# Kernel tuning notes

Hardware: AMD Instinct MI355X
Metric: run time of the kernel (lower is better)

The kernel has to match this reference:

```python
import math
import jax, jax.numpy as jnp
from jax import lax
import numpy as np

D_MODEL = 1024
BATCH = 8
SEQ = 4096
DEPTH = 4

MIX_HALF = D_MODEL // 2
HEAD_DIM = 64
ROT_DIMS = HEAD_DIM // 4
ROPE_THETA = 500000.0
GLA_DK = 64
GLA_DV = 128
N_GLA_HEADS = MIX_HALF // GLA_DV
GLA_GATE_RANK = 16
GLA_GATE_NORMALIZER = 16.0
GLA_CHUNK = 64
N_SWA_HEADS = MIX_HALF // HEAD_DIM
N_SWA_KV_HEADS = 2
WINDOW = 128
N_DIFF_HEADS = MIX_HALF // (2 * HEAD_DIM)
Q_BLOCK = 128
HGRN_EXPAND = 128
N_HGRN_HEADS = MIX_HALF // HGRN_EXPAND
HGRN_DV = MIX_HALF // N_HGRN_HEADS
HGRN_CHUNK = 64
D_FF = 2816
CONV_WIDTH = 3
N_EVEN = (DEPTH + 1) // 2
N_ODD = DEPTH // 2
EVEN_SPLITS = (N_GLA_HEADS * GLA_DK, N_GLA_HEADS * GLA_DK, N_GLA_HEADS * GLA_DV, N_GLA_HEADS * GLA_DV,
               GLA_GATE_RANK, N_SWA_HEADS * HEAD_DIM, N_SWA_KV_HEADS * HEAD_DIM, N_SWA_KV_HEADS * HEAD_DIM)
ODD_SPLITS = (N_DIFF_HEADS * 2 * HEAD_DIM, N_DIFF_HEADS * 2 * HEAD_DIM, N_DIFF_HEADS * 2 * HEAD_DIM,
              N_HGRN_HEADS * HGRN_EXPAND, N_HGRN_HEADS * HGRN_EXPAND, N_HGRN_HEADS * HGRN_DV, N_HGRN_HEADS * HGRN_DV)


F32 = jnp.float32


def rms_norm(x, w, eps=1e-6):
    x32 = x.astype(F32)
    y = x32 * lax.rsqrt(jnp.mean(x32 * x32, axis=-1, keepdims=True) + eps)
    return (y * w.astype(F32)).astype(x.dtype)


def split_cols(t, sizes):
    idx = np.cumsum(np.array(sizes))[:-1].tolist()
    return jnp.split(t, idx, axis=-1)


def rope_tables(positions):
    inv_freq = ROPE_THETA ** (-jnp.arange(0, ROT_DIMS, 2, dtype=F32) / ROT_DIMS)
    ang = positions.astype(F32)[..., None] * inv_freq
    return jnp.cos(ang), jnp.sin(ang)


def apply_partial_rope(x, cos, sin):
    half = ROT_DIMS // 2
    shape = cos.shape[:2] + (1,) * (x.ndim - 3) + (half,)
    cs = cos.reshape(shape).astype(x.dtype)
    sn = sin.reshape(shape).astype(x.dtype)
    x1 = x[..., :half]
    x2 = x[..., half:ROT_DIMS]
    return jnp.concatenate([x1 * cs - x2 * sn, x2 * cs + x1 * sn, x[..., ROT_DIMS:]], axis=-1)


def gated_linear_chunked(q, k, v, log_g, chunk):
    bsz, seq, nh, dk = q.shape
    dv = v.shape[-1]
    n = seq // chunk

    def to_chunks(t):
        return t.reshape(bsz, n, chunk, nh, t.shape[-1]).transpose(1, 0, 3, 2, 4)

    qc, kc, vc = to_chunks(q), to_chunks(k), to_chunks(v)
    gc = to_chunks(log_g.astype(F32))
    causal = jnp.tril(jnp.ones((chunk, chunk), dtype=bool))[:, :, None]

    def step(state, inp):
        qb, kb, vb, gb = inp
        qb, kb, vb = qb.astype(F32), kb.astype(F32), vb.astype(F32)
        bcum = lax.cumsum(gb, axis=2)
        diff = bcum[:, :, :, None, :] - bcum[:, :, None, :, :]
        decay = jnp.exp(jnp.where(causal, diff, -jnp.inf))
        scores = jnp.einsum('bhik,bhjk,bhijk->bhij', qb, kb, decay)
        intra = jnp.einsum('bhij,bhjv->bhiv', scores, vb)
        inter = jnp.einsum('bhik,bhkv->bhiv', qb * jnp.exp(bcum), state)
        total = bcum[:, :, -1, :]
        state = state * jnp.exp(total)[..., None] + jnp.einsum(
            'bhjk,bhjv->bhkv', kb * jnp.exp(total[:, :, None, :] - bcum), vb)
        return state, intra + inter

    state0 = jnp.zeros((bsz, nh, dk, dv), F32)
    _, out = lax.scan(step, state0, (qc, kc, vc, gc))
    return out.transpose(1, 0, 3, 2, 4).reshape(bsz, seq, nh, dv).astype(v.dtype)


def sliding_window_sink_attention(q, k, v, sinks):
    bsz, seq, hq, d = q.shape
    hkv = k.shape[2]
    grp = hq // hkv
    nb = seq // WINDOW
    qb = q.reshape(bsz, nb, WINDOW, hkv, grp, d)

    def with_prev(t):
        tb = t.reshape(bsz, nb, WINDOW, hkv, d)
        prev = jnp.concatenate([jnp.zeros_like(tb[:, :1]), tb[:, :-1]], axis=1)
        return jnp.concatenate([prev, tb], axis=2)

    kk, vv = with_prev(k), with_prev(v)
    s = jnp.einsum('bnqhgd,bnkhd->bnhgqk', qb, kk).astype(F32) * (d ** -0.5)
    qi = jnp.arange(WINDOW)[:, None] + WINDOW
    kj = jnp.arange(2 * WINDOW)[None, :]
    rel = qi - kj
    band = (rel >= 0) & (rel < WINDOW)
    blk = jnp.arange(nb)[:, None, None]
    mask = band[None] & ((blk > 0) | (kj >= WINDOW)[None])
    s = jnp.where(mask[None, :, None, None], s, -jnp.inf)
    sink = sinks.astype(F32).reshape(1, 1, hkv, grp, 1, 1)
    m = jnp.maximum(jnp.max(s, axis=-1, keepdims=True), sink)
    p = jnp.exp(s - m)
    p = p / (jnp.sum(p, axis=-1, keepdims=True) + jnp.exp(sink - m))
    o = jnp.einsum('bnhgqk,bnkhd->bnqhgd', p.astype(v.dtype), vv)
    return o.reshape(bsz, seq, hq, d)


def differential_attention(q, k, v, lam):
    bsz, seq, nh, _, d = q.shape
    nb = seq // Q_BLOCK
    qblocks = q.reshape(bsz, nb, Q_BLOCK, nh, 2, d).transpose(1, 0, 2, 3, 4, 5)
    kpos = jnp.arange(seq)
    scale = d ** -0.5

    def one_block(args):
        qb, n = args
        s = jnp.einsum('bqhmd,bkhmd->bhmqk', qb, k).astype(F32) * scale
        qpos = n * Q_BLOCK + jnp.arange(Q_BLOCK)
        s = jnp.where(kpos[None, :] <= qpos[:, None], s, -jnp.inf)
        p = jax.nn.softmax(s, axis=-1)
        a = p[:, :, 0] - lam * p[:, :, 1]
        return jnp.einsum('bhqk,bkhe->bqhe', a.astype(v.dtype), v)

    out = lax.map(one_block, (qblocks, jnp.arange(nb)))
    return out.transpose(1, 0, 2, 3, 4).reshape(bsz, seq, nh, v.shape[-1])


def even_mixer(h, w_in, gla_gate_w, gla_gate_b, gla_norm_w, swa_sinks, w_out, cos, sin):
    bsz, seq, _ = h.shape
    gq, gk, gv, gr, glr, sq, sk, sv = split_cols(h @ w_in, EVEN_SPLITS)
    gq = gq.reshape(bsz, seq, N_GLA_HEADS, GLA_DK) * (GLA_DK ** -0.5)
    gk = gk.reshape(bsz, seq, N_GLA_HEADS, GLA_DK)
    gv = gv.reshape(bsz, seq, N_GLA_HEADS, GLA_DV)
    log_a = jax.nn.log_sigmoid((glr @ gla_gate_w + gla_gate_b).astype(F32)) / GLA_GATE_NORMALIZER
    log_a = log_a.reshape(bsz, seq, N_GLA_HEADS, GLA_DK)
    o_gla = gated_linear_chunked(gq, gk, gv, log_a, GLA_CHUNK)
    o_gla = rms_norm(o_gla, gla_norm_w).reshape(bsz, seq, -1) * jax.nn.silu(gr)
    sq = apply_partial_rope(sq.reshape(bsz, seq, N_SWA_HEADS, HEAD_DIM), cos, sin)
    sk = apply_partial_rope(sk.reshape(bsz, seq, N_SWA_KV_HEADS, HEAD_DIM), cos, sin)
    sv = sv.reshape(bsz, seq, N_SWA_KV_HEADS, HEAD_DIM)
    o_swa = sliding_window_sink_attention(sq, sk, sv, swa_sinks).reshape(bsz, seq, -1)
    return jnp.concatenate([o_gla, o_swa], axis=-1) @ w_out


def odd_mixer(h, w_in, diff_lambda, diff_norm_w, lb, hgrn_norm_w, w_out, cos, sin, lam_init):
    bsz, seq, _ = h.shape
    dq, dk, dv, hq, hf, hi, hg = split_cols(h @ w_in, ODD_SPLITS)
    dq = apply_partial_rope(dq.reshape(bsz, seq, N_DIFF_HEADS, 2, HEAD_DIM), cos, sin)
    dk = apply_partial_rope(dk.reshape(bsz, seq, N_DIFF_HEADS, 2, HEAD_DIM), cos, sin)
    dv = dv.reshape(bsz, seq, N_DIFF_HEADS, 2 * HEAD_DIM)
    lv = diff_lambda.astype(F32)
    lam = jnp.exp(jnp.sum(lv[0] * lv[1])) - jnp.exp(jnp.sum(lv[2] * lv[3])) + lam_init
    o_diff = differential_attention(dq, dk, dv, lam)
    o_diff = rms_norm(o_diff, diff_norm_w).reshape(bsz, seq, -1) * (1.0 - lam_init)
    hq = (jax.nn.silu(hq) * (HGRN_EXPAND ** -0.5)).reshape(bsz, seq, N_HGRN_HEADS, HGRN_EXPAND)
    z = hf.astype(F32)
    log_f = jnp.logaddexp(jnp.log(lb), jnp.log1p(-lb) + jax.nn.log_sigmoid(z))
    k_in = (1.0 - lb) * jax.nn.sigmoid(-z)
    log_f = log_f.reshape(bsz, seq, N_HGRN_HEADS, HGRN_EXPAND)
    k_in = k_in.reshape(bsz, seq, N_HGRN_HEADS, HGRN_EXPAND)
    hi = hi.reshape(bsz, seq, N_HGRN_HEADS, HGRN_DV)
    o_h = gated_linear_chunked(hq, k_in, hi, log_f, HGRN_CHUNK)
    o_h = rms_norm(o_h, hgrn_norm_w).reshape(bsz, seq, -1) * jax.nn.silu(hg)
    return jnp.concatenate([o_diff, o_h], axis=-1) @ w_out


def conv_ffn(h, w_in, conv_w, conv_b, w_out):
    a, u = jnp.split(h @ w_in, 2, axis=-1)
    ap = jnp.pad(a, ((0, 0), (CONV_WIDTH - 1, 0), (0, 0)))
    a = ap[:, :-2] * conv_w[0] + ap[:, 1:-1] * conv_w[1] + ap[:, 2:] * conv_w[2] + conv_b
    return (jax.nn.silu(a) * u) @ w_out


def setup_inputs(seed: int = 0) -> dict:
    key = jax.random.key(seed)
    ks = jax.random.split(key, 32)

    def nrm(k, shape, s):
        return jax.random.normal(k, shape, F32) * s

    offsets = jax.random.randint(ks[2], (BATCH, 1), 0, 4096, dtype=jnp.int32)
    return {
        'x': nrm(ks[0], (BATCH, SEQ, D_MODEL), 1.0),
        'c': nrm(ks[1], (BATCH, D_MODEL), 1.0),
        'positions': offsets + jnp.arange(SEQ, dtype=jnp.int32)[None, :],
        'mod_w': nrm(ks[3], (DEPTH, D_MODEL, 6 * D_MODEL), 0.5 * D_MODEL ** -0.5),
        'mod_b': nrm(ks[4], (DEPTH, 6 * D_MODEL), 0.01),
        'norm_mix_w': 1.0 + nrm(ks[5], (DEPTH, D_MODEL), 0.02),
        'norm_ffn_w': 1.0 + nrm(ks[6], (DEPTH, D_MODEL), 0.02),
        'ev_w_in': nrm(ks[7], (N_EVEN, D_MODEL, sum(EVEN_SPLITS)), D_MODEL ** -0.5),
        'gla_gate_w': nrm(ks[8], (N_EVEN, GLA_GATE_RANK, N_GLA_HEADS * GLA_DK), GLA_GATE_RANK ** -0.5),
        'gla_gate_b': nrm(ks[9], (N_EVEN, N_GLA_HEADS * GLA_DK), 0.01),
        'gla_norm_w': 1.0 + nrm(ks[10], (N_EVEN, GLA_DV), 0.02),
        'swa_sinks': nrm(ks[11], (N_EVEN, N_SWA_HEADS), 1.0),
        'ev_w_out': nrm(ks[12], (N_EVEN, D_MODEL, D_MODEL), D_MODEL ** -0.5),
        'od_w_in': nrm(ks[13], (N_ODD, D_MODEL, sum(ODD_SPLITS)), D_MODEL ** -0.5),
        'diff_lambda': nrm(ks[14], (N_ODD, 4, HEAD_DIM), 0.1),
        'diff_norm_w': 1.0 + nrm(ks[15], (N_ODD, 2 * HEAD_DIM), 0.02),
        'hgrn_lb_logits': nrm(ks[16], (N_ODD, N_HGRN_HEADS * HGRN_EXPAND), 1.0),
        'hgrn_norm_w': 1.0 + nrm(ks[17], (N_ODD, HGRN_DV), 0.02),
        'od_w_out': nrm(ks[18], (N_ODD, D_MODEL, D_MODEL), D_MODEL ** -0.5),
        'ffn_w_in': nrm(ks[19], (DEPTH, D_MODEL, 2 * D_FF), D_MODEL ** -0.5),
        'ffn_conv_w': nrm(ks[20], (DEPTH, CONV_WIDTH, D_FF), CONV_WIDTH ** -0.5),
        'ffn_conv_b': nrm(ks[21], (DEPTH, D_FF), 0.01),
        'ffn_w_out': nrm(ks[22], (DEPTH, D_FF, D_MODEL), D_FF ** -0.5),
        'final_norm_w': 1.0 + nrm(ks[23], (D_MODEL,), 0.02),
    }


def reference(x, c, positions, mod_w, mod_b, norm_mix_w, norm_ffn_w, ev_w_in, gla_gate_w, gla_gate_b,
              gla_norm_w, swa_sinks, ev_w_out, od_w_in, diff_lambda, diff_norm_w, hgrn_lb_logits,
              hgrn_norm_w, od_w_out, ffn_w_in, ffn_conv_w, ffn_conv_b, ffn_w_out, final_norm_w):
    cos, sin = rope_tables(positions)
# ... rest of the reference not shown
```

## Files before the change

### kernel.hip

```cpp
#include <hip/hip_runtime.h>
#include <hip/hip_cooperative_groups.h>
#include <hip/hip_bf16.h>
#include <cstdio>
#include <cstdint>
#include <cmath>
__device__ __forceinline__ int otid_() { int t = threadIdx.x; asm volatile("" : "+v"(t)); return t; }
namespace pg8 {
#define PG8_LAS __attribute__((address_space(3)))
typedef unsigned short bf16_t;
typedef short bf16x8 __attribute__((ext_vector_type(8)));
typedef float f32x4 __attribute__((ext_vector_type(4)));
typedef unsigned u32x4 __attribute__((ext_vector_type(4)));
constexpr int BM = 256, BK = 64, HALF = 128, HTB = HALF * BK * 2  , STAGE_BYTES = 8 * HTB, NXCD = 8, WGM = 8;

__host__ __device__ __forceinline__ int lds_byte(int r, int c) { const int st = (r >> 4) * 2 + (c >> 5), rr = r & 15, cc = c & 31, ob = rr * 64 + cc * 2; return st * 1024 + (ob ^ (((ob >> 9) & 1) << 5)); }
__host__ __device__ __forceinline__ void stage_rc(int b, int& R, int& C) { const int st = b / 1024, sb = b % 1024, swz = sb ^ (((sb >> 9) & 1) << 5); R = (st >> 1) * 16 + swz / 64; C = (st & 1) * 32 + (swz % 64) / 2; }
__host__ __device__ __forceinline__ int perm32(int rho) { const int n = rho >> 4, i = rho & 15; return 8 * (i >> 2) + 4 * n + (i & 3); }

struct Unit { int pm, pn; };
struct Gemm { const bf16_t* A; const bf16_t* Bt; int M, N, K; };

struct StaticOrder {
    int nM, nN, nwg, G, c;
    __host__ __device__ void init(int M, int N, int G_, int c_) { nM = M / BM; nN = N / BM; nwg = nM * nN; G = G_; c = c_; }
// ... 303 lines not shown
  #define CMASK(P0,P1,t) do{int jb_=(t)-(NT-4); if(jb_>=0)cmask(P0,P1,jb_,qrel,hi);}while(0)
  #define ENDW(tt) do{ if((tt)+3<NT){WAIT_BAR(2);} else if((tt)+2<NT){WAIT_BAR(1);} else {WAIT_BAR(0);} }while(0)
  for(;t+1<NT;t+=2){
    STEP(pB0,pB1,pA0,pA1,t,(t+3<NT),(t+1<NT),(t+1<NT));       ENDW(t);   RESC(); ROT();
    STEP(pA0,pA1,pB0,pB1,t+1,(t+4<NT),(t+2<NT),(t+2<NT));     ENDW(t+1); RESC(); ROT();
  }
  STEP(pB0,pB1,pA0,pA1,NT-1,false,false,false); RESC();
  { float sacc=pB0[0]+pB0[1]; _Pragma("unroll") for(int r=2;r<16;++r)sacc+=pB0[r]; _Pragma("unroll") for(int r=0;r<16;++r)sacc+=pB1[r]; l_reg+=sacc;
    pw0=(u32x4){PKW(pB0,0),PKW(pB0,2),PKW(pB0,4),PKW(pB0,6)};pw1=(u32x4){PKW(pB0,8),PKW(pB0,10),PKW(pB0,12),PKW(pB0,14)};pw2=(u32x4){PKW(pB1,0),PKW(pB1,2),PKW(pB1,4),PKW(pB1,6)};pw3=(u32x4){PKW(pB1,8),PKW(pB1,10),PKW(pB1,12),PKW(pB1,14)};
    SBAR(); pv(o,vb0+sl_cur,PAF(0),PAF(1),PAF(2),PAF(3)); }
  #undef PKW
  #undef PAF
  #undef VFR
  #undef PIN
  #undef MX3
  #undef GAPA
  #undef GAPB
  #undef EX
  #undef VRD
  #undef KRD
  #undef STEP
  #undef ENDW
  {auto rr=__builtin_amdgcn_permlane32_swap(__float_as_uint(l_reg),__float_as_uint(l_reg),false,false);l_reg=__uint_as_float(rr[0])+__uint_as_float(rr[1]);}
  if(hi==0)wsf[32+r32]=l_reg;asm volatile("s_waitcnt lgkmcnt(0)":::"memory");
  float rli[16];
  #pragma unroll
  for(int r=0;r<16;++r)rli[r]=__builtin_amdgcn_rcpf(wsf[32+crow(r,hi)]);
  bf16*Ow=O+(rowbase+q0+wid*QBLK)*PITO;
  { bf16*stg=(bf16*)(shm+LDS_OST)+wid*2048;
    #pragma unroll
    for(int r=0;r<16;++r){const int orow=crow(r,hi);
      #pragma unroll
      for(int d0=0;d0<2;++d0)stg[orow*64+d0*32+r32]=__float2bfloat16(o[d0][r]*rli[r]);}
    asm volatile("s_waitcnt lgkmcnt(0)":::"memory");
    #pragma unroll
    for(int i=0;i<4;++i){const int row=i*8+(lane>>3),ch=lane&7; const u32x4 v=*(const u32x4*)(stg+row*64+ch*8); ATTN_STORE16(Ow+(long)row*PITO+ch*8,v);} }
  asm volatile("s_waitcnt lgkmcnt(0)\n\ts_barrier":::"memory");
  #undef DMA_K
  #undef DMA_V
  #undef CMASK
  #undef START
  #undef RESC
  #undef ROT
}
constexpr int ATTN_LDS_BYTES=LDS_BYTES;
#undef SBAR
#undef WAIT_BAR
}

namespace cg = cooperative_groups;
typedef unsigned short bf16_t;
typedef float f32x4 __attribute__((ext_vector_type(4)));
typedef float f32x16 __attribute__((ext_vector_type(16)));
typedef unsigned u32x4 __attribute__((ext_vector_type(4)));
typedef unsigned u32x2 __attribute__((ext_vector_type(2)));
typedef short bf16x8 __attribute__((ext_vector_type(8)));
#define LAS3 __attribute__((address_space(3)))

constexpr int T_ = 32768, DM_ = 1024, SEQ_ = 4096, DFF_ = 2816;
constexpr int NTHR = 512;
constexpr int LDS_BYTES = 147456;
constexpr size_t MiB_ = 1u << 20;
constexpr size_t WS_MOD = 0, WS_COS = 1 * MiB_, WS_SIN = 2 * MiB_, WS_BAR = 3 * MiB_;
constexpr size_t WS_WIN = 4 * MiB_, WS_WOUT = 11 * MiB_, WS_FIN = 13 * MiB_, WS_FOUT = 24 * MiB_;
constexpr size_t WS_A = 32 * MiB_, WS_X2 = 96 * MiB_, WS_ST = 160 * MiB_, WS_TOT = 224 * MiB_, WS_R1 = 226 * MiB_, WS_END = 450 * MiB_;
constexpr size_t WS_HP = WS_ST, WS_HU = WS_ST + 12 * MiB_, WS_HA = WS_ST + 24 * MiB_;
constexpr float LOG2E_ = 1.4426950408889634f;
constexpr float QSCALE_ = 0.125f * 1.4426950408889634f;

struct Params {
    const float* x; const float* c; const int* positions; const float* mod_w; const float* mod_b; const float* norm_mix_w; const float* norm_ffn_w;
    const float* ev_w_in; const float* gla_gate_w; const float* gla_gate_b; const float* gla_norm_w; const float* swa_sinks; const float* ev_w_out;
    const float* od_w_in; const float* diff_lambda; const float* diff_norm_w; const float* hgrn_lb_logits; const float* hgrn_norm_w; const float* od_w_out;
    const float* ffn_w_in; const float* ffn_conv_w; const float* ffn_conv_b; const float* ffn_w_out; const float* final_norm_w;
    float* out; unsigned char* ws; unsigned long long pad[6];
};

__device__ __forceinline__ unsigned pk2(float lo, float hi) {
    typedef float f32x2_t __attribute__((ext_vector_type(2))); typedef __bf16 bf16x2_t __attribute__((ext_vector_type(2)));
    f32x2_t v = {lo, hi}; bf16x2_t b = __builtin_convertvector(v, bf16x2_t); return __builtin_bit_cast(unsigned, b);
}
__device__ __forceinline__ float bflo(unsigned u) { return __uint_as_float(u << 16); }
__device__ __forceinline__ float bfhi(unsigned u) { return __uint_as_float(u & 0xffff0000u); }
__device__ __forceinline__ float sigmoidf_(float x) { return 1.f / (1.f + __expf(-x)); }
__device__ __forceinline__ float siluf_(float x) { return x / (1.f + __expf(-x)); }
__device__ __forceinline__ float wave_sum(float v) {
#pragma unroll
    for (int o = 1; o < 64; o <<= 1) v += __shfl_xor(v, o);
    return v;
}
__device__ __forceinline__ int crow_(int r, int hi) { return (r & 3) + 8 * (r >> 2) + 4 * hi; }

namespace pg8 {
struct EpiProj {
    static constexpr bool PERM = true, AFTER_DRAIN = false;
    bf16_t* O; int ldc; unsigned ropemask; unsigned scalemask; float scale; const float* cs; const float* sn;
    __device__ __forceinline__ void operator()(const f32x4 (&acc)[2][2][4][2], const Unit& u, int wr, int wc, int fr, int fq) const {
        const int row0 = u.pm * BM + wr * 64 + fr; const int col0 = u.pn * BM + wc * 32 + 8 * fq;
#pragma unroll
        for (int bj = 0; bj < 2; ++bj) {
            const int grp = u.pn * 2 + bj;
            const bool rope = ((ropemask >> grp) & 1u) && ((wc & 1) == 0);
            const float sc = ((scalemask >> grp) & 1u) ? scale : 1.f;
#pragma unroll
            for (int ai = 0; ai < 2; ++ai)
#pragma unroll
                for (int m = 0; m < 4; ++m) {
                    const int row = row0 + ai * HALF + m * 16;
                    f32x4 v0 = acc[ai][bj][m][0], v1 = acc[ai][bj][m][1];
                    if (rope) {
                        const f32x4 c0 = *(const f32x4*)(cs + (size_t)row * 8), c1 = *(const f32x4*)(cs + (size_t)row * 8 + 4);
                        const f32x4 s0 = *(const f32x4*)(sn + (size_t)row * 8), s1 = *(const f32x4*)(sn + (size_t)row * 8 + 4);
                        const float sg = (fq == 0) ? -1.f : 1.f;
#pragma unroll
                        for (int e = 0; e < 4; ++e) {
                            const float p0 = __shfl_xor(v0[e], 16), p1 = __shfl_xor(v1[e], 16);
                            const float r0 = v0[e] * c0[e] + sg * p0 * s0[e], r1 = v1[e] * c1[e] + sg * p1 * s1[e];
                            if (fq < 2) { v0[e] = r0; v1[e] = r1; }
                        }
                    }
                    v0 = v0 * sc; v1 = v1 * sc;
                    u32x4 w; w.x = pk2(v0[0], v0[1]); w.y = pk2(v0[2], v0[3]); w.z = pk2(v1[0], v1[1]); w.w = pk2(v1[2], v1[3]);
                    *(u32x4*)(O + (size_t)row * ldc + col0 + bj * HALF) = w;
                    asm volatile("" ::: "memory");
                }
        }
    }
};
struct EpiRes {
    static constexpr bool PERM = false, AFTER_DRAIN = false;
    const float* xin; float* xout; const float* gate;
    __device__ __forceinline__ void operator()(const f32x4 (&acc)[2][2][4][2], const Unit& u, int wr, int wc, int fr, int fq) const {
        const int col0 = u.pn * BM + wc * 32 + 4 * fq;
#pragma unroll
        for (int ai = 0; ai < 2; ++ai)
#pragma unroll
            for (int m = 0; m < 4; ++m) {
                const int row = u.pm * BM + ai * HALF + wr * 64 + m * 16 + fr;
                const float* g = gate + (size_t)(row >> 12) * 6144;
                const size_t off = (size_t)row * 1024 + col0;
#pragma unroll
                for (int bj = 0; bj < 2; ++bj)
#pragma unroll
                    for (int n = 0; n < 2; ++n) {
                        const int cc = bj * HALF + n * 16;
                        const f32x4 g4 = *(const f32x4*)(g + col0 + cc);
                        const f32x4 x4 = *(const f32x4*)(xin + off + cc);
                        *(f32x4*)(xout + off + cc) = x4 + g4 * acc[ai][bj][m][n];
                    }
                asm volatile("" ::: "memory");
            }
    }
};
struct EpiFfn {
    static constexpr bool PERM = true, AFTER_DRAIN = false;
    bf16_t* G; float* HP; float* HU; float* HA; const float* cw; const float* cb;
    __device__ __forceinline__ void operator()(const f32x4 (&acc)[2][2][4][2], const Unit& u, int wr, int wc, int fr, int fq) const {
        const int ch0 = u.pn * 128 + wc * 32 + 8 * fq;
        f32x4 w0[2], w1[2], w2[2], bb[2];
#pragma unroll
        for (int n = 0; n < 2; ++n) { w0[n] = *(const f32x4*)(cw + ch0 + 4 * n); w1[n] = *(const f32x4*)(cw + DFF_ + ch0 + 4 * n); w2[n] = *(const f32x4*)(cw + 2 * DFF_ + ch0 + 4 * n); bb[n] = *(const f32x4*)(cb + ch0 + 4 * n); }
        const int lane = fr + 16 * fq;
        const int src1 = (lane & ~15) | ((fr + 15) & 15), src2 = (lane & ~15) | ((fr + 14) & 15);
#pragma unroll
        for (int ai = 0; ai < 2; ++ai) {
            const int seg = u.pm * 4 + ai * 2 + wr;
#pragma unroll
            for (int m = 0; m < 4; ++m) {
// ... 219 lines not shown
    const bf16_t* proj = (const bf16_t*)(p.ws + WS_R1); bf16_t* A = (bf16_t*)(p.ws + WS_A);
    bf16_t* Ks = (bf16_t*)C.lds;
    bf16_t* Vt = (bf16_t*)(C.lds + 27648);
    const int tid = C.tid, lane = C.lane, wid = C.wave, r32 = lane & 31, hi = lane >> 5;
    const float* sinks = p.swa_sinks + (l >> 1) * 8;
    for (int u = blockIdx.x; u < 1024; u += gridDim.x) {
        const int b = u >> 7, kvh = (u >> 6) & 1, qb = u & 63, q0 = qb * 64; const size_t rowbase = (size_t)b * SEQ_;
        for (int c = tid; c < 1536; c += NTHR) {
            const int kk = c >> 3, ch = c & 7, pl = q0 - 128 + kk;
            u32x4 kv = (u32x4){0u, 0u, 0u, 0u}, vv = (u32x4){0u, 0u, 0u, 0u};
            if (pl >= 0) { const bf16_t* src = proj + (rowbase + pl) * 2560 + 2304 + kvh * 64 + ch * 8; kv = *(const u32x4*)src; vv = *(const u32x4*)(src + 128); }
            *(u32x4*)(Ks + kk * 72 + ch * 8) = kv;
            bf16_t* vd = Vt + (ch * 8) * 200 + kk;
            vd[0] = (bf16_t)(vv.x & 0xffffu); vd[200] = (bf16_t)(vv.x >> 16); vd[400] = (bf16_t)(vv.y & 0xffffu); vd[600] = (bf16_t)(vv.y >> 16);
            vd[800] = (bf16_t)(vv.z & 0xffffu); vd[1000] = (bf16_t)(vv.z >> 16); vd[1200] = (bf16_t)(vv.w & 0xffffu); vd[1400] = (bf16_t)(vv.w >> 16);
        }
        __syncthreads();
        const int g = wid >> 1, qh = kvh * 4 + g, qhalf = wid & 1, pq = q0 + 32 * qhalf + r32;
        const bf16_t* qsrc = proj + (rowbase + pq) * 2560 + 1792 + qh * 64;
        bf16x8 qr[4];
#pragma unroll
        for (int d0 = 0; d0 < 4; ++d0) qr[d0] = *(const bf16x8*)(qsrc + d0 * 16 + hi * 8);
        f32x16 s[5];
#pragma unroll
        for (int t = 0; t < 5; ++t) {
            f32x16 a = {};
#pragma unroll
            for (int d0 = 0; d0 < 4; ++d0) {
                const bf16x8 kf = *(const bf16x8*)(Ks + (32 * (qhalf + t) + r32) * 72 + d0 * 16 + hi * 8);
                a = __builtin_amdgcn_mfma_f32_32x32x16_bf16(kf, qr[d0], a, 0, 0, 0);
            }
            s[t] = a;
        }
        const float sink2 = sinks[qh] * LOG2E_;
        float mx = sink2;
#pragma unroll
        for (int t = 0; t < 5; ++t)
#pragma unroll
            for (int r = 0; r < 16; ++r) {
                const int pk = q0 - 128 + 32 * (qhalf + t) + crow_(r, hi);
                const bool valid = (pk >= 0) && (pk <= pq) && (pq - pk < 128);
                const float v = valid ? s[t][r] : -INFINITY; s[t][r] = v; mx = fmaxf(mx, v);
            }
        mx = fmaxf(mx, __shfl_xor(mx, 32));
        float sum = 0.f;
#pragma unroll
        for (int t = 0; t < 5; ++t)
#pragma unroll
            for (int r = 0; r < 16; ++r) { const float e = __builtin_amdgcn_exp2f(s[t][r] - mx); s[t][r] = e; sum += e; }
        sum += __shfl_xor(sum, 32);
        sum += __builtin_amdgcn_exp2f(sink2 - mx);
        const float inv = 1.f / sum;
        f32x16 o[2]; o[0] = f32x16{}; o[1] = f32x16{};
#pragma unroll
        for (int t = 0; t < 5; ++t)
#pragma unroll
            for (int ss = 0; ss < 2; ++ss) {
                u32x4 pw; pw.x = pk2(s[t][8 * ss + 0], s[t][8 * ss + 1]); pw.y = pk2(s[t][8 * ss + 2], s[t][8 * ss + 3]); pw.z = pk2(s[t][8 * ss + 4], s[t][8 * ss + 5]); pw.w = pk2(s[t][8 * ss + 6], s[t][8 * ss + 7]);
                const bf16x8 pf = __builtin_bit_cast(bf16x8, pw);
#pragma unroll
                for (int dt = 0; dt < 2; ++dt) {
                    const bf16_t* vp = Vt + (32 * dt + r32) * 200 + 32 * (qhalf + t) + 16 * ss + 4 * hi;
                    const u32x2 lo = *(const u32x2*)vp, h2 = *(const u32x2*)(vp + 8);
                    u32x4 vw; vw.x = lo.x; vw.y = lo.y; vw.z = h2.x; vw.w = h2.y;
                    o[dt] = __builtin_amdgcn_mfma_f32_32x32x16_bf16(__builtin_bit_cast(bf16x8, vw), pf, o[dt], 0, 0, 0);
                }
            }
        bf16_t* orow = A + (rowbase + pq) * 1024 + 512 + qh * 64;
#pragma unroll
        for (int dt = 0; dt < 2; ++dt)
#pragma unroll
            for (int g4 = 0; g4 < 4; ++g4) {
                u32x2 q; q.x = pk2(o[dt][4 * g4] * inv, o[dt][4 * g4 + 1] * inv); q.y = pk2(o[dt][4 * g4 + 2] * inv, o[dt][4 * g4 + 3] * inv);
                *(u32x2*)(orow + 32 * dt + 8 * g4 + 4 * hi) = q;
            }
        __syncthreads();
    }
}

template <int MODE> struct LaCfg {
    static constexpr int DK = MODE ? 128 : 64, LQ = DK + 8, LG = DK + 4, PITCH = MODE ? 3584 : 2560, NG = DK / 8;
    static constexpr int QCOL = MODE ? 1536 : 0, KCOL = MODE ? 0 : 256, ZCOL = MODE ? 2048 : 512, VCOL = MODE ? 2560 : 768, GCOL = MODE ? 3072 : 1280, OCOL = MODE ? 512 : 0;
    static constexpr int O_QB = 0, O_KB = O_QB + 64 * LQ * 2, O_GF = O_KB + 64 * LQ * 2, O_VT = O_GF + 64 * LG * 4, O_SC = O_VT + 128 * 72 * 2, O_QE = O_SC + 64 * 72 * 2,
                         O_KT = O_QE + 64 * LQ * 2  , O_SEG = O_KT + DK * 72 * 2, O_RED = O_SEG + 8 * 128 * 4, O_END = O_RED + 8 * 64 * 4;
    static_assert(O_END <= LDS_BYTES, "LA LDS map");
};
__device__ __forceinline__ void unpack8(const u32x4 w, float (&f)[8]) { f[0] = bflo(w.x); f[1] = bfhi(w.x); f[2] = bflo(w.y); f[3] = bfhi(w.y); f[4] = bflo(w.z); f[5] = bfhi(w.z); f[6] = bflo(w.w); f[7] = bfhi(w.w); }
__device__ __forceinline__ u32x4 pack8(const float (&f)[8]) { u32x4 w; w.x = pk2(f[0], f[1]); w.y = pk2(f[2], f[3]); w.z = pk2(f[4], f[5]); w.w = pk2(f[6], f[7]); return w; }
__device__ __forceinline__ void ld8f(const float* p, float (&f)[8]) { const f32x4 a = *(const f32x4*)p, b = *(const f32x4*)(p + 4); f[0] = a[0]; f[1] = a[1]; f[2] = a[2]; f[3] = a[3]; f[4] = b[0]; f[5] = b[1]; f[6] = b[2]; f[7] = b[3]; }

template <int MODE, bool NEEDQ> __device__ __forceinline__ void la_load(const Ctx& C, int l, int b, int h, int c, bf16_t* Qb, bf16_t* Kb, float* Gf, bf16_t* Vt) {
    typedef LaCfg<MODE> Cf; const Params& p = C.p; const int j = l >> 1;
    const bf16_t* proj = (const bf16_t*)(p.ws + WS_R1);
    const size_t row0 = (size_t)b * SEQ_ + (size_t)c * 64;
    constexpr int NG = Cf::NG;
    for (int u = C.tid; u < 64 * NG; u += NTHR) {
        const int r = u / NG, kk = (u % NG) * 8;
        const bf16_t* rp = proj + (row0 + r) * Cf::PITCH + h * Cf::DK + kk;
        float z[8], kv[8], lg[8];
        unpack8(*(const u32x4*)(rp + Cf::ZCOL), z);
        if (MODE == 0) {
            unpack8(*(const u32x4*)(rp + Cf::KCOL), kv);
            const float* gb = p.gla_gate_b + j * 256 + h * 64 + kk;
#pragma unroll
            for (int e = 0; e < 8; ++e) { const float x = z[e] + gb[e]; lg[e] = (fminf(x, 0.f) * LOG2E_ - __log2f(1.f + __expf(-fabsf(x)))) * (1.f / 16.f); }
        } else {
            const float* lg0 = p.hgrn_lb_logits + h * 128 + kk;
#pragma unroll
            for (int e = 0; e < 8; ++e) {
                const float lb = (j == 0) ? 0.f : sigmoidf_(lg0[512 + e] - lg0[e]);
                const float sg = 1.f / (1.f + __expf(-z[e])), sgn = 1.f / (1.f + __expf(z[e]));
                lg[e] = __log2f(lb + (1.f - lb) * sg); kv[e] = (1.f - lb) * sgn;
            }
        }
        *(u32x4*)(Kb + r * Cf::LQ + kk) = pack8(kv);
        float* gd = Gf + r * Cf::LG + kk;
        *(f32x4*)gd = (f32x4){lg[0], lg[1], lg[2], lg[3]}; *(f32x4*)(gd + 4) = (f32x4){lg[4], lg[5], lg[6], lg[7]};
        if (NEEDQ) {
            float q[8]; unpack8(*(const u32x4*)(rp + Cf::QCOL), q);
#pragma unroll
            for (int e = 0; e < 8; ++e) q[e] = MODE ? siluf_(q[e]) * 0.08838834764831845f : q[e] * 0.125f;
            *(u32x4*)(Qb + r * Cf::LQ + kk) = pack8(q);
        }
    }
    for (int u = C.tid; u < 64 * 16; u += NTHR) {
        const int r = u >> 4, g8 = u & 15;
        const u32x4 w = *(const u32x4*)(proj + (row0 + r) * Cf::PITCH + Cf::VCOL + h * 128 + g8 * 8);
        bf16_t* vd = Vt + (g8 * 8) * 72 + r;
        vd[0] = (bf16_t)(w.x & 0xffffu); vd[72] = (bf16_t)(w.x >> 16); vd[144] = (bf16_t)(w.y & 0xffffu); vd[216] = (bf16_t)(w.y >> 16);
        vd[288] = (bf16_t)(w.z & 0xffffu); vd[360] = (bf16_t)(w.z >> 16); vd[432] = (bf16_t)(w.w & 0xffffu); vd[504] = (bf16_t)(w.w >> 16);
    }
}
template <int MODE> __device__ __forceinline__ void la_cumsum(const Ctx& C, float* Gf, float* segs) {
    typedef LaCfg<MODE> Cf; constexpr int DK = Cf::DK, NSEG = NTHR / DK, RPS = 64 / NSEG;
    const int k = C.tid % DK, seg = C.tid / DK;
    float v[RPS];
#pragma unroll
    for (int i = 0; i < RPS; ++i) v[i] = Gf[(seg * RPS + i) * Cf::LG + k];
#pragma unroll
    for (int i = 1; i < RPS; ++i) v[i] += v[i - 1];
    segs[seg * DK + k] = v[RPS - 1];
    __syncthreads();
    float off = 0.f;
#pragma unroll
    for (int s = 0; s < NSEG; ++s) { const float t = segs[s * DK + k]; off += (s < seg) ? t : 0.f; }
#pragma unroll
    for (int i = 0; i < RPS; ++i) Gf[(seg * RPS + i) * Cf::LG + k] = v[i] + off;
}

template <int MODE> __device__ __forceinline__ void phase_la_p1(const Ctx& C, int l) {
    typedef LaCfg<MODE> Cf; const Params& p = C.p; constexpr int DK = Cf::DK, LQ = Cf::LQ, LG = Cf::LG, NG = Cf::NG;
    bf16_t* Kb = (bf16_t*)(C.lds + Cf::O_KB); float* Gf = (float*)(C.lds + Cf::O_GF); bf16_t* Vt = (bf16_t*)(C.lds + Cf::O_VT);
    bf16_t* KhT = (bf16_t*)(C.lds + Cf::O_KT); float* segs = (float*)(C.lds + Cf::O_SEG);
    bf16_t* ST = (bf16_t*)(p.ws + WS_ST); float* TOT = (float*)(p.ws + WS_TOT);
    const int r16 = C.lane & 15, g = C.lane >> 4, w = C.wave;
    for (int it = blockIdx.x; it < 2048; it += gridDim.x) {
        const int bh = it >> 6, c = it & 63, b = bh >> 2, h = bh & 3;
        la_load<MODE, false>(C, l, b, h, c, nullptr, Kb, Gf, Vt);
        __syncthreads();
        la_cumsum<MODE>(C, Gf, segs);
        __syncthreads();
        for (int u = C.tid; u < 64 * NG; u += NTHR) {
            const int r = u / NG, kk = (u % NG) * 8;
            float kv[8], gj[8], gt[8];
            unpack8(*(const u32x4*)(Kb + r * LQ + kk), kv); ld8f(Gf + r * LG + kk, gj); ld8f(Gf + 63 * LG + kk, gt);
            bf16_t* kd = KhT + kk * 72 + r;
#pragma unroll
            for (int e = 0; e < 8; e += 2) { const unsigned pw = pk2(kv[e] * __builtin_amdgcn_exp2f(gt[e] - gj[e]), kv[e + 1] * __builtin_amdgcn_exp2f(gt[e + 1] - gj[e + 1]));
                kd[e * 72] = (bf16_t)(pw & 0xffffu); kd[(e + 1) * 72] = (bf16_t)(pw >> 16); }
        }
        if (C.tid < DK) TOT[(size_t)it * 128 + C.tid] = Gf[63 * LG + C.tid];
        __syncthreads();
        {
            const bf16x8 b0 = *(const bf16x8*)(Vt + (16 * w + r16) * 72 + 8 * g), b1 = *(const bf16x8*)(Vt + (16 * w + r16) * 72 + 32 + 8 * g);
            bf16_t* so = ST + (size_t)it * DK * 128 + (size_t)(16 * w + r16) * DK + 4 * g;
#pragma unroll
            for (int mt = 0; mt < DK / 16; ++mt) {
                const bf16x8 a0 = *(const bf16x8*)(KhT + (16 * mt + r16) * 72 + 8 * g), a1 = *(const bf16x8*)(KhT + (16 * mt + r16) * 72 + 32 + 8 * g);
                f32x4 acc = (f32x4){0.f, 0.f, 0.f, 0.f};
                acc = __builtin_amdgcn_mfma_f32_16x16x32_bf16(a0, b0, acc, 0, 0, 0);
                acc = __builtin_amdgcn_mfma_f32_16x16x32_bf16(a1, b1, acc, 0, 0, 0);
                u32x2 q; q.x = pk2(acc[0], acc[1]); q.y = pk2(acc[2], acc[3]);
                *(u32x2*)(so + 16 * mt) = q;
            }
        }
        __syncthreads();
    }
}

template <int MODE> __device__ __forceinline__ void phase_la_p2(const Ctx& C) {
    typedef LaCfg<MODE> Cf; const Params& p = C.p; constexpr int DK = Cf::DK, NG = Cf::NG;
    bf16_t* ST = (bf16_t*)(p.ws + WS_ST); const float* TOT = (const float*)(p.ws + WS_TOT);
    for (int u = blockIdx.x * NTHR + C.tid; u < 32 * 128 * NG; u += gridDim.x * NTHR) {
        const int k8 = u % NG, v = (u / NG) & 127, bh = u / (NG * 128);
        float S[8];
#pragma unroll
        for (int e = 0; e < 8; ++e) S[e] = 0.f;
        bf16_t* base = ST + (size_t)bh * 64 * DK * 128 + (size_t)v * DK + k8 * 8;
        const float* tb = TOT + (size_t)bh * 64 * 128 + k8 * 8;
#pragma unroll 4
        for (int c = 0; c < 64; ++c) {
            u32x4* ptr = (u32x4*)(base + (size_t)c * DK * 128);
            float kvv[8], dc[8]; unpack8(*ptr, kvv); ld8f(tb + c * 128, dc);
            *ptr = pack8(S);
#pragma unroll
            for (int e = 0; e < 8; ++e) S[e] = S[e] * __builtin_amdgcn_exp2f(dc[e]) + kvv[e];
        }
    }
}

template <int MODE> __device__ __forceinline__ void phase_la_p3(const Ctx& C, int l) {
    typedef LaCfg<MODE> Cf; const Params& p = C.p; constexpr int DK = Cf::DK, LQ = Cf::LQ, LG = Cf::LG, NG = Cf::NG, NKS = DK / 32;
    bf16_t* Qb = (bf16_t*)(C.lds + Cf::O_QB); bf16_t* Kb = (bf16_t*)(C.lds + Cf::O_KB); float* Gf = (float*)(C.lds + Cf::O_GF); bf16_t* Vt = (bf16_t*)(C.lds + Cf::O_VT);
    bf16_t* Sc = (bf16_t*)(C.lds + Cf::O_SC); bf16_t* Qe = (bf16_t*)(C.lds + Cf::O_QE); float* segs = (float*)(C.lds + Cf::O_SEG); float* red = (float*)(C.lds + Cf::O_RED);
    const bf16_t* ST = (const bf16_t*)(p.ws + WS_ST); const bf16_t* proj = (const bf16_t*)(p.ws + WS_R1); bf16_t* A = (bf16_t*)(p.ws + WS_A);
    const float* nw = (MODE ? p.hgrn_norm_w : p.gla_norm_w) + (l >> 1) * 128;
    const int r16 = C.lane & 15, g = C.lane >> 4, w = C.wave;
    const f32x4 nw4 = *(const f32x4*)(nw + 16 * w + 4 * g);
    for (int it = blockIdx.x; it < 2048; it += gridDim.x) {
        const int bh = it >> 6, c = it & 63, b = bh >> 2, h = bh & 3;
        bf16x8 sfr[NKS];
        { const bf16_t* sp = ST + (size_t)it * DK * 128 + (size_t)(16 * w + r16) * DK + 8 * g;
#pragma unroll
          for (int ks = 0; ks < NKS; ++ks) sfr[ks] = *(const bf16x8*)(sp + 32 * ks); }
        la_load<MODE, true>(C, l, b, h, c, Qb, Kb, Gf, Vt);
        for (int u = C.tid; u < 64 * 72 / 8; u += NTHR) *(u32x4*)(Sc + u * 8) = (u32x4){0u, 0u, 0u, 0u};
        __syncthreads();
        la_cumsum<MODE>(C, Gf, segs);
        __syncthreads();
        for (int t = w; t < 10; t += 8) {
            const int I = (t >= 6) ? 3 : (t >= 3) ? 2 : (t >= 1) ? 1 : 0, J = t - I * (I + 1) / 2;
            f32x4 acc = (f32x4){0.f, 0.f, 0.f, 0.f};
#pragma unroll
            for (int ks = 0; ks < NKS; ++ks) {
                const int kc = 32 * ks + 8 * g;
                float gref[8], gj[8], gi[8], kv[8], qv[8];
                ld8f(Gf + (16 * J + 15) * LG + kc, gref); ld8f(Gf + (16 * J + r16) * LG + kc, gj); ld8f(Gf + (16 * I + r16) * LG + kc, gi);
                unpack8(*(const u32x4*)(Kb + (16 * J + r16) * LQ + kc), kv); unpack8(*(const u32x4*)(Qb + (16 * I + r16) * LQ + kc), qv);
#pragma unroll
                for (int e = 0; e < 8; ++e) { kv[e] *= __builtin_amdgcn_exp2f(gref[e] - gj[e]); qv[e] *= __builtin_amdgcn_exp2f(gi[e] - gref[e]); }
                acc = __builtin_amdgcn_mfma_f32_16x16x32_bf16(__builtin_bit_cast(bf16x8, pack8(kv)), __builtin_bit_cast(bf16x8, pack8(qv)), acc, 0, 0, 0);
            }
            if (I == J) {
#pragma unroll
                for (int e = 0; e < 4; ++e) if (4 * g + e > r16) acc[e] = 0.f;
            }
            u32x2 q; q.x = pk2(acc[0], acc[1]); q.y = pk2(acc[2], acc[3]);
            *(u32x2*)(Sc + (16 * I + r16) * 72 + 16 * J + 4 * g) = q;
        }
        for (int u = C.tid; u < 64 * NG; u += NTHR) {
            const int r = u / NG, kk = (u % NG) * 8;
            float qv[8], gi[8]; unpack8(*(const u32x4*)(Qb + r * LQ + kk), qv); ld8f(Gf + r * LG + kk, gi);
#pragma unroll
            for (int e = 0; e < 8; ++e) qv[e] *= __builtin_amdgcn_exp2f(gi[e]);
            *(u32x4*)(Qe + r * LQ + kk) = pack8(qv);
        }
        __syncthreads();
        f32x4 o[4];
        {
            const bf16x8 v0 = *(const bf16x8*)(Vt + (16 * w + r16) * 72 + 8 * g), v1 = *(const bf16x8*)(Vt + (16 * w + r16) * 72 + 32 + 8 * g);
#pragma unroll
            for (int nt = 0; nt < 4; ++nt) {
                f32x4 acc = (f32x4){0.f, 0.f, 0.f, 0.f};
                acc = __builtin_amdgcn_mfma_f32_16x16x32_bf16(v0, *(const bf16x8*)(Sc + (16 * nt + r16) * 72 + 8 * g), acc, 0, 0, 0);
                if (nt >= 2) acc = __builtin_amdgcn_mfma_f32_16x16x32_bf16(v1, *(const bf16x8*)(Sc + (16 * nt + r16) * 72 + 32 + 8 * g), acc, 0, 0, 0);
#pragma unroll
                for (int ks = 0; ks < NKS; ++ks) acc = __builtin_amdgcn_mfma_f32_16x16x32_bf16(sfr[ks], *(const bf16x8*)(Qe + (16 * nt + r16) * LQ + 32 * ks + 8 * g), acc, 0, 0, 0);
                o[nt] = acc;
                float ss = acc[0] * acc[0] + acc[1] * acc[1] + acc[2] * acc[2] + acc[3] * acc[3];
                ss += __shfl_xor(ss, 16); ss += __shfl_xor(ss, 32);
                if (g == 0) red[w * 64 + 16 * nt + r16] = ss;
            }
        }
        __syncthreads();
#pragma unroll
        for (int nt = 0; nt < 4; ++nt) {
            float tot = 0.f;
#pragma unroll
            for (int ww = 0; ww < 8; ++ww) tot += red[ww * 64 + 16 * nt + r16];
            const float rs = rsqrtf(tot * (1.f / 128.f) + 1e-6f);
            const size_t row = (size_t)b * SEQ_ + (size_t)c * 64 + 16 * nt + r16;
            const u32x2 gw = *(const u32x2*)(proj + row * Cf::PITCH + Cf::GCOL + h * 128 + 16 * w + 4 * g);
            u32x2 q; q.x = pk2(o[nt][0] * rs * nw4[0] * siluf_(bflo(gw.x)), o[nt][1] * rs * nw4[1] * siluf_(bfhi(gw.x)));
            q.y = pk2(o[nt][2] * rs * nw4[2] * siluf_(bflo(gw.y)), o[nt][3] * rs * nw4[3] * siluf_(bfhi(gw.y)));
            *(u32x2*)(A + row * 1024 + Cf::OCOL + h * 128 + 16 * w + 4 * g) = q;
        }
        __syncthreads();
    }
}


#define LAS __attribute__((address_space(3)))
#define XB_TMO      128
#define XB_XCNT(j)  (256  + 64 * (j))
#define XB_XSUB(j)  (1280 + 64 * (j))
#define XB_XGEN(j)  (2304 + 64 * (j))
#define XB_TOP      3328
#define XB_TOPGEN   3392
#define XCD_BAR_WORDS 3456
#define XB_SPIN_CAP (1u << 18)

__device__ __forceinline__ unsigned xb_ld(unsigned* p)              { return __hip_atomic_load(p, __ATOMIC_RELAXED, __HIP_MEMORY_SCOPE_AGENT); }
__device__ __forceinline__ unsigned xb_add(unsigned* p, unsigned v) { return __hip_atomic_fetch_add(p, v, __ATOMIC_RELAXED, __HIP_MEMORY_SCOPE_AGENT); }
__device__ __forceinline__ unsigned xb_xcc_id() { return (unsigned)__builtin_amdgcn_s_getreg((3 << 11) | 20) & 0xFu; }
#define XB_SPIN(cond, bar) do { unsigned _sp = 0; while (cond) { __builtin_amdgcn_s_sleep(1); \
    if ((++_sp & 255u) == 0u) { if (xb_ld(&(bar)[XB_TMO])) break; if (_sp > XB_SPIN_CAP) { atomicAdd(&(bar)[XB_TMO], 1u); break; } } } } while (0)

struct XcdBarrier {
// ... 236 lines not shown
```

Measured before the change: 6.235 ms.

## Prefetch next linear-attention chunk into registers and cache per-head gate params

Splits the linear-attention chunk load into a global fetch into registers and a later LDS store, and issues the fetch for the next chunk while the current one is being computed. This hides global-memory latency behind compute. Per-head gate bias and HGRN lower-bound sigmoids are now computed once per head into a small LDS area instead of once per element. Sigmoid and SiLU use a hardware reciprocal, and the HGRN gate reuses exp(-z) with clamping, at the cost of extra register pressure from the prefetch buffers.

Measured after the change: 5.906 ms. -5.3%, faster.

```diff
diff --git a/kernel.hip b/kernel.hip
--- a/kernel.hip
+++ b/kernel.hip
@@ -409,8 +409,8 @@
 }
 __device__ __forceinline__ float bflo(unsigned u) { return __uint_as_float(u << 16); }
 __device__ __forceinline__ float bfhi(unsigned u) { return __uint_as_float(u & 0xffff0000u); }
-__device__ __forceinline__ float sigmoidf_(float x) { return 1.f / (1.f + __expf(-x)); }
-__device__ __forceinline__ float siluf_(float x) { return x / (1.f + __expf(-x)); }
+__device__ __forceinline__ float sigmoidf_(float x) { return __builtin_amdgcn_rcpf(1.f + __expf(-x)); }
+__device__ __forceinline__ float siluf_(float x) { return x * __builtin_amdgcn_rcpf(1.f + __expf(-x)); }
 __device__ __forceinline__ float wave_sum(float v) {
 #pragma unroll
     for (int o = 1; o < 64; o <<= 1) v += __shfl_xor(v, o);
@@ -796,53 +796,73 @@
     static constexpr int DK = MODE ? 128 : 64, LQ = DK + 8, LG = DK + 4, PITCH = MODE ? 3584 : 2560, NG = DK / 8;
     static constexpr int QCOL = MODE ? 1536 : 0, KCOL = MODE ? 0 : 256, ZCOL = MODE ? 2048 : 512, VCOL = MODE ? 2560 : 768, GCOL = MODE ? 3072 : 1280, OCOL = MODE ? 512 : 0;
     static constexpr int O_QB = 0, O_KB = O_QB + 64 * LQ * 2, O_GF = O_KB + 64 * LQ * 2, O_VT = O_GF + 64 * LG * 4, O_SC = O_VT + 128 * 72 * 2, O_QE = O_SC + 64 * 72 * 2,
-                         O_KT = O_QE + 64 * LQ * 2  , O_SEG = O_KT + DK * 72 * 2, O_RED = O_SEG + 8 * 128 * 4, O_END = O_RED + 8 * 64 * 4;
+                         O_KT = O_QE + 64 * LQ * 2  , O_SEG = O_KT + DK * 72 * 2, O_RED = O_SEG + 8 * 128 * 4, O_PAR = O_RED + 8 * 64 * 4, O_END = O_PAR + 128 * 4;
     static_assert(O_END <= LDS_BYTES, "LA LDS map");
 };
 __device__ __forceinline__ void unpack8(const u32x4 w, float (&f)[8]) { f[0] = bflo(w.x); f[1] = bfhi(w.x); f[2] = bflo(w.y); f[3] = bfhi(w.y); f[4] = bflo(w.z); f[5] = bfhi(w.z); f[6] = bflo(w.w); f[7] = bfhi(w.w); }
 __device__ __forceinline__ u32x4 pack8(const float (&f)[8]) { u32x4 w; w.x = pk2(f[0], f[1]); w.y = pk2(f[2], f[3]); w.z = pk2(f[4], f[5]); w.w = pk2(f[6], f[7]); return w; }
 __device__ __forceinline__ void ld8f(const float* p, float (&f)[8]) { const f32x4 a = *(const f32x4*)p, b = *(const f32x4*)(p + 4); f[0] = a[0]; f[1] = a[1]; f[2] = a[2]; f[3] = a[3]; f[4] = b[0]; f[5] = b[1]; f[6] = b[2]; f[7] = b[3]; }
 
-template <int MODE, bool NEEDQ> __device__ __forceinline__ void la_load(const Ctx& C, int l, int b, int h, int c, bf16_t* Qb, bf16_t* Kb, float* Gf, bf16_t* Vt) {
-    typedef LaCfg<MODE> Cf; const Params& p = C.p; const int j = l >> 1;
-    const bf16_t* proj = (const bf16_t*)(p.ws + WS_R1);
+template <int MODE> struct LaRaw { static constexpr int NI = 64 * LaCfg<MODE>::NG / NTHR; u32x4 z[NI], k[NI], q[NI], v[2]; };
+template <int MODE, bool NEEDQ> __device__ __forceinline__ void la_fetch(const Ctx& C, int b, int h, int c, LaRaw<MODE>& R) {
+    typedef LaCfg<MODE> Cf; const bf16_t* proj = (const bf16_t*)(C.p.ws + WS_R1);
     const size_t row0 = (size_t)b * SEQ_ + (size_t)c * 64;
-    constexpr int NG = Cf::NG;
-    for (int u = C.tid; u < 64 * NG; u += NTHR) {
-        const int r = u / NG, kk = (u % NG) * 8;
+#pragma unroll
+    for (int it = 0; it < LaRaw<MODE>::NI; ++it) {
+        const int u = C.tid + it * NTHR, r = u / Cf::NG, kk = (u % Cf::NG) * 8;
         const bf16_t* rp = proj + (row0 + r) * Cf::PITCH + h * Cf::DK + kk;
-        float z[8], kv[8], lg[8];
-        unpack8(*(const u32x4*)(rp + Cf::ZCOL), z);
+        R.z[it] = *(const u32x4*)(rp + Cf::ZCOL);
+        if (MODE == 0) R.k[it] = *(const u32x4*)(rp + Cf::KCOL);
+        if (NEEDQ) R.q[it] = *(const u32x4*)(rp + Cf::QCOL);
+    }
+#pragma unroll
+    for (int it = 0; it < 2; ++it) {
+        const int u = C.tid + it * NTHR, r = u >> 4, g8 = u & 15;
+        R.v[it] = *(const u32x4*)(proj + (row0 + r) * Cf::PITCH + Cf::VCOL + h * 128 + g8 * 8);
+    }
+}
+template <int MODE, bool NEEDQ> __device__ __forceinline__ void la_store(const Ctx& C, const LaRaw<MODE>& R, const float* par, bf16_t* Qb, bf16_t* Kb, float* Gf, bf16_t* Vt) {
+    typedef LaCfg<MODE> Cf;
+#pragma unroll
+    for (int it = 0; it < LaRaw<MODE>::NI; ++it) {
+        const int u = C.tid + it * NTHR, r = u / Cf::NG, kk = (u % Cf::NG) * 8;
+        float z[8], kv[8], lg[8], pc[8];
+        unpack8(R.z[it], z); ld8f(par + kk, pc);
         if (MODE == 0) {
-            unpack8(*(const u32x4*)(rp + Cf::KCOL), kv);
-            const float* gb = p.gla_gate_b + j * 256 + h * 64 + kk;
-#pragma unroll
-            for (int e = 0; e < 8; ++e) { const float x = z[e] + gb[e]; lg[e] = (fminf(x, 0.f) * LOG2E_ - __log2f(1.f + __expf(-fabsf(x)))) * (1.f / 16.f); }
+            unpack8(R.k[it], kv);
+#pragma unroll
+            for (int e = 0; e < 8; ++e) { const float x = z[e] + pc[e]; lg[e] = (fminf(x, 0.f) * LOG2E_ - __log2f(1.f + __expf(-fabsf(x)))) * (1.f / 16.f); }
         } else {
-            const float* lg0 = p.hgrn_lb_logits + h * 128 + kk;
 #pragma unroll
             for (int e = 0; e < 8; ++e) {
-                const float lb = (j == 0) ? 0.f : sigmoidf_(lg0[512 + e] - lg0[e]);
-                const float sg = 1.f / (1.f + __expf(-z[e])), sgn = 1.f / (1.f + __expf(z[e]));
-                lg[e] = __log2f(lb + (1.f - lb) * sg); kv[e] = (1.f - lb) * sgn;
+                const float zz = fminf(fmaxf(z[e], -60.f), 60.f), ez = __expf(-zz), sg = __builtin_amdgcn_rcpf(1.f + ez), lb = pc[e];
+                lg[e] = __log2f(lb + (1.f - lb) * sg); kv[e] = (1.f - lb) * (ez * sg);
             }
         }
         *(u32x4*)(Kb + r * Cf::LQ + kk) = pack8(kv);
         float* gd = Gf + r * Cf::LG + kk;
         *(f32x4*)gd = (f32x4){lg[0], lg[1], lg[2], lg[3]}; *(f32x4*)(gd + 4) = (f32x4){lg[4], lg[5], lg[6], lg[7]};
         if (NEEDQ) {
-            float q[8]; unpack8(*(const u32x4*)(rp + Cf::QCOL), q);
+            float q[8]; unpack8(R.q[it], q);
 #pragma unroll
             for (int e = 0; e < 8; ++e) q[e] = MODE ? siluf_(q[e]) * 0.08838834764831845f : q[e] * 0.125f;
             *(u32x4*)(Qb + r * Cf::LQ + kk) = pack8(q);
         }
     }
-    for (int u = C.tid; u < 64 * 16; u += NTHR) {
-        const int r = u >> 4, g8 = u & 15;
-        const u32x4 w = *(const u32x4*)(proj + (row0 + r) * Cf::PITCH + Cf::VCOL + h * 128 + g8 * 8);
+#pragma unroll
+    for (int it = 0; it < 2; ++it) {
+        const int u = C.tid + it * NTHR, r = u >> 4, g8 = u & 15;
+        const u32x4 w = R.v[it];
         bf16_t* vd = Vt + (g8 * 8) * 72 + r;
         vd[0] = (bf16_t)(w.x & 0xffffu); vd[72] = (bf16_t)(w.x >> 16); vd[144] = (bf16_t)(w.y & 0xffffu); vd[216] = (bf16_t)(w.y >> 16);
         vd[288] = (bf16_t)(w.z & 0xffffu); vd[360] = (bf16_t)(w.z >> 16); vd[432] = (bf16_t)(w.w & 0xffffu); vd[504] = (bf16_t)(w.w >> 16);
+    }
+}
+template <int MODE> __device__ __forceinline__ void la_params(const Ctx& C, int l, int h, float* par) {
+    typedef LaCfg<MODE> Cf; const int j = l >> 1;
+    if (C.tid < Cf::DK) {
+        if (MODE == 0) par[C.tid] = C.p.gla_gate_b[j * 256 + h * 64 + C.tid];
+        else { const float* lg0 = C.p.hgrn_lb_logits + h * 128 + C.tid; par[C.tid] = (j == 0) ? 0.f : sigmoidf_(lg0[512] - lg0[0]); }
     }
 }
 template <int MODE> __device__ __forceinline__ void la_cumsum(const Ctx& C, float* Gf, float* segs) {
@@ -868,9 +888,14 @@
     bf16_t* KhT = (bf16_t*)(C.lds + Cf::O_KT); float* segs = (float*)(C.lds + Cf::O_SEG);
     bf16_t* ST = (bf16_t*)(p.ws + WS_ST); float* TOT = (float*)(p.ws + WS_TOT);
     const int r16 = C.lane & 15, g = C.lane >> 4, w = C.wave;
+    float* par = (float*)(C.lds + Cf::O_PAR);
+    LaRaw<MODE> R; int hcur = -1;
+    if ((int)blockIdx.x < 2048) la_fetch<MODE, false>(C, (int)blockIdx.x >> 8, ((int)blockIdx.x >> 6) & 3, (int)blockIdx.x & 63, R);
     for (int it = blockIdx.x; it < 2048; it += gridDim.x) {
         const int bh = it >> 6, c = it & 63, b = bh >> 2, h = bh & 3;
-        la_load<MODE, false>(C, l, b, h, c, nullptr, Kb, Gf, Vt);
+        if (h != hcur) { la_params<MODE>(C, l, h, par); hcur = h; __syncthreads(); }
+        la_store<MODE, false>(C, R, par, nullptr, Kb, Gf, Vt);
+        { const int nx = it + (int)gridDim.x; if (nx < 2048) la_fetch<MODE, false>(C, nx >> 8, (nx >> 6) & 3, nx & 63, R); }
         __syncthreads();
         la_cumsum<MODE>(C, Gf, segs);
         __syncthreads();
@@ -931,13 +956,18 @@
     const float* nw = (MODE ? p.hgrn_norm_w : p.gla_norm_w) + (l >> 1) * 128;
     const int r16 = C.lane & 15, g = C.lane >> 4, w = C.wave;
     const f32x4 nw4 = *(const f32x4*)(nw + 16 * w + 4 * g);
+    float* par = (float*)(C.lds + Cf::O_PAR);
+    LaRaw<MODE> R; int hcur = -1;
+    if ((int)blockIdx.x < 2048) la_fetch<MODE, true>(C, (int)blockIdx.x >> 8, ((int)blockIdx.x >> 6) & 3, (int)blockIdx.x & 63, R);
     for (int it = blockIdx.x; it < 2048; it += gridDim.x) {
         const int bh = it >> 6, c = it & 63, b = bh >> 2, h = bh & 3;
         bf16x8 sfr[NKS];
         { const bf16_t* sp = ST + (size_t)it * DK * 128 + (size_t)(16 * w + r16) * DK + 8 * g;
 #pragma unroll
           for (int ks = 0; ks < NKS; ++ks) sfr[ks] = *(const bf16x8*)(sp + 32 * ks); }
-        la_load<MODE, true>(C, l, b, h, c, Qb, Kb, Gf, Vt);
+        if (h != hcur) { la_params<MODE>(C, l, h, par); hcur = h; __syncthreads(); }
+        la_store<MODE, true>(C, R, par, Qb, Kb, Gf, Vt);
+        { const int nx = it + (int)gridDim.x; if (nx < 2048) la_fetch<MODE, true>(C, nx >> 8, (nx >> 6) & 3, nx & 63, R); }
         for (int u = C.tid; u < 64 * 72 / 8; u += NTHR) *(u32x4*)(Sc + u * 8) = (u32x4){0u, 0u, 0u, 0u};
         __syncthreads();
         la_cumsum<MODE>(C, Gf, segs);
```
